# Kernel optimization log

Measured on AMD Instinct MI355X. Metric: run time of the kernel, lower is better.

The kernel has to match this reference:

```python
"""Hybrid bidirectional encoder trunk (DEPTH layers), run on two request groups with shared weights.

Each layer: h = RMSNorm(x); one combined input projection of h is partitioned into three parallel
head groups: (A) a multi-scale centred pooling mixer (4 channel groups, windows 2/4/8/16),
(B) bidirectional grouped-query self-attention with per-head RMS-normalised q/k and 2-D axial rotary
positions on a GRID_W-wide token grid, swept in 128-query blocks, and (C) 4-head cross-attention into
256 memory tokens. Every group has its own SiLU gate path from the same projection. Gated group outputs
are concatenated, passed through one output projection, RMS-normalised (sandwich norm) and added to x.

Inputs:  x_prompt (BATCH, SEQ, D_MODEL), x_sample (DEC_BATCH, DEC_SEQ, D_MODEL),
         mem_prompt (BATCH, 256, D_MODEL), mem_sample (DEC_BATCH, 256, D_MODEL), per-layer stacked weights.
Outputs: (y_prompt (BATCH, SEQ, D_MODEL), y_sample (DEC_BATCH, DEC_SEQ, D_MODEL)).
"""
import jax, jax.numpy as jnp
from jax import lax
import numpy as np

D_MODEL = 1024
BATCH = 16
SEQ = 2048
DEPTH = 2
DEC_BATCH = 4
DEC_SEQ = 4096

GRID_W = 64
N_MEM = 256
HEAD_DIM = 64
N_HEADS = 8
N_KV_HEADS = 2
ATTN_W = N_HEADS * HEAD_DIM
KV_W = N_KV_HEADS * HEAD_DIM
POOL_W = 256
POOL_WINDOWS = (2, 4, 8, 16)
POOL_GROUP = POOL_W // len(POOL_WINDOWS)
N_XHEADS = 4
XATTN_W = N_XHEADS * HEAD_DIM
MIX_W = POOL_W + ATTN_W + XATTN_W
IN_W = 2 * POOL_W + 2 * ATTN_W + 2 * KV_W + 2 * XATTN_W
Q_BLOCK = 128
ROPE_THETA = 10000.0
ROPE_PAIRS = HEAD_DIM // 4
EPS = 1e-6


def rms_norm(x, g):
    xf = x.astype(jnp.float32)
    y = xf * lax.rsqrt(jnp.mean(xf * xf, axis=-1, keepdims=True) + EPS)
    return (y * g.astype(jnp.float32)).astype(x.dtype)


def axial_rope(T):
    rows = T // GRID_W
    row = jnp.repeat(jnp.arange(rows), GRID_W).astype(jnp.float32)
    col = jnp.tile(jnp.arange(GRID_W), rows).astype(jnp.float32)
    freqs = ROPE_THETA ** (-jnp.arange(ROPE_PAIRS, dtype=jnp.float32) / ROPE_PAIRS)
    ang = jnp.stack([row[:, None] * freqs, col[:, None] * freqs], axis=1)
    return jnp.cos(ang), jnp.sin(ang)


def apply_rope(x, cos, sin):
    B, T, H, D = x.shape
    xr = x.astype(jnp.float32).reshape(B, T, H, 2, 2, ROPE_PAIRS)
    a, b = xr[..., 0, :], xr[..., 1, :]
    c, s = cos[None, :, None], sin[None, :, None]
    out = jnp.stack([a * c - b * s, b * c + a * s], axis=-2)
    return out.reshape(B, T, H, D).astype(x.dtype)


def multiscale_pool(u, pool_w, pool_scale):
    B, T, _ = u.shape
    uf = u.astype(jnp.float32)
    cs = jnp.concatenate([jnp.zeros((B, 1, POOL_W), jnp.float32), jnp.cumsum(uf, axis=1)], axis=1)
    t = jnp.arange(T)
    outs = []
    for g, w in enumerate(POOL_WINDOWS):
        lo = jnp.clip(t - w // 2, 0, T)
        hi = jnp.clip(t + w - w // 2, 0, T)
        sl = slice(g * POOL_GROUP, (g + 1) * POOL_GROUP)
        csg = cs[:, :, sl]
        cnt = (hi - lo).astype(jnp.float32)[None, :, None]
        mean = (jnp.take(csg, hi, axis=1) - jnp.take(csg, lo, axis=1)) / cnt
        d = (mean - uf[:, :, sl]).astype(u.dtype)
        outs.append(jnp.einsum('btc,cd->btd', d, pool_w[g]))
    return jnp.concatenate(outs, axis=-1) * pool_scale


def block_self_attention(q, k, v):
    B, T, H, D = q.shape
    G = H // N_KV_HEADS
    nb = T // Q_BLOCK
    qb = q.reshape(B, nb, Q_BLOCK, N_KV_HEADS, G, D).transpose(1, 0, 2, 3, 4, 5)
    scale = D ** -0.5

    def one_block(qblk):
        s = jnp.einsum('bqkgd,bskd->bkgqs', qblk, k, preferred_element_type=jnp.float32) * scale
        p = jax.nn.softmax(s, axis=-1)
        return jnp.einsum('bkgqs,bskd->bqkgd', p.astype(v.dtype), v)

    o = lax.map(one_block, qb)
    return o.transpose(1, 0, 2, 3, 4, 5).reshape(B, T, H * D)


def memory_attention(q, k, v):
    B, T, XH, D = q.shape
    s = jnp.einsum('bthd,bmhd->bhtm', q, k, preferred_element_type=jnp.float32) * (D ** -0.5)
    p = jax.nn.softmax(s, axis=-1)
    return jnp.einsum('bhtm,bmhd->bthd', p.astype(v.dtype), v).reshape(B, T, XH * D)


SPLITS = [int(i) for i in np.cumsum([POOL_W, POOL_W, ATTN_W, KV_W, KV_W, ATTN_W, XATTN_W])]


def hybrid_layer(x, mem, cos, sin, norm_pre, norm_post, w_in, pool_w, pool_scale,
                 q_norm, k_norm, mem_norm, w_mem_kv, w_out):
    B, T, _ = x.shape
    h = rms_norm(x, norm_pre)
    z = jnp.einsum('btd,de->bte', h, w_in)
    u_pool, g_pool, q, k, v, g_attn, q_x, g_x = jnp.split(z, SPLITS, axis=-1)

    pool_out = multiscale_pool(u_pool, pool_w, pool_scale) * jax.nn.silu(g_pool)

    q = apply_rope(rms_norm(q.reshape(B, T, N_HEADS, HEAD_DIM), q_norm), cos, sin)
    k = apply_rope(rms_norm(k.reshape(B, T, N_KV_HEADS, HEAD_DIM), k_norm), cos, sin)
    v = v.reshape(B, T, N_KV_HEADS, HEAD_DIM)
    attn_out = block_self_attention(q, k, v) * jax.nn.silu(g_attn)

    mh = rms_norm(mem, mem_norm)
    kv_m = jnp.einsum('bmd,de->bme', mh, w_mem_kv)
    k_m, v_m = jnp.split(kv_m, [XATTN_W], axis=-1)
    M = mem.shape[1]
    x_out = memory_attention(q_x.reshape(B, T, N_XHEADS, HEAD_DIM),
                             k_m.reshape(B, M, N_XHEADS, HEAD_DIM),
                             v_m.reshape(B, M, N_XHEADS, HEAD_DIM)) * jax.nn.silu(g_x)

    mix = jnp.concatenate([pool_out, attn_out, x_out], axis=-1)
    y = jnp.einsum('bte,ed->btd', mix, w_out)
    return x + rms_norm(y, norm_post)


def run_trunk(x, mem, norm_pre, norm_post, w_in, pool_w, pool_scale,
              q_norm, k_norm, mem_norm, w_mem_kv, w_out):
    cos, sin = axial_rope(x.shape[1])
    for l in range(DEPTH):
        x = hybrid_layer(x, mem, cos, sin, norm_pre[l], norm_post[l], w_in[l], pool_w[l], pool_scale[l],
                         q_norm[l], k_norm[l], mem_norm[l], w_mem_kv[l], w_out[l])
    return x


def setup_inputs(seed: int = 0) -> dict:
    key = jax.random.key(seed)
    ks = jax.random.split(key, 16)
    f32 = jnp.float32

    def gain(k, shape):
        return 1.0 + 0.02 * jax.random.normal(k, shape, f32)

    return {
        "x_prompt": jax.random.normal(ks[0], (BATCH, SEQ, D_MODEL), f32),
        "x_sample": jax.random.normal(ks[1], (DEC_BATCH, DEC_SEQ, D_MODEL), f32),
        "mem_prompt": jax.random.normal(ks[2], (BATCH, N_MEM, D_MODEL), f32),
        "mem_sample": jax.random.normal(ks[3], (DEC_BATCH, N_MEM, D_MODEL), f32),
        "norm_pre": gain(ks[4], (DEPTH, D_MODEL)),
        "norm_post": gain(ks[5], (DEPTH, D_MODEL)),
        "w_in": jax.random.normal(ks[6], (DEPTH, D_MODEL, IN_W), f32) * D_MODEL ** -0.5,
        "pool_w": jax.random.normal(ks[7], (DEPTH, len(POOL_WINDOWS), POOL_GROUP, POOL_GROUP), f32) * POOL_GROUP ** -0.5,
        "pool_scale": 1.0 + 0.1 * jax.random.normal(ks[8], (DEPTH, POOL_W), f32),
        "q_norm": gain(ks[9], (DEPTH, HEAD_DIM)),
        "k_norm": gain(ks[10], (DEPTH, HEAD_DIM)),
        "mem_norm": gain(ks[11], (DEPTH, D_MODEL)),
        "w_mem_kv": jax.random.normal(ks[12], (DEPTH, D_MODEL, 2 * XATTN_W), f32) * D_MODEL ** -0.5,
        "w_out": jax.random.normal(ks[13], (DEPTH, MIX_W, D_MODEL), f32) * MIX_W ** -0.5,
    }


def reference(x_prompt, x_sample, mem_prompt, mem_sample, norm_pre, norm_post, w_in, pool_w, pool_scale,
              q_norm, k_norm, mem_norm, w_mem_kv, w_out):
    y_prompt = run_trunk(x_prompt, mem_prompt, norm_pre, norm_post, w_in, pool_w, pool_scale,
                         q_norm, k_norm, mem_norm, w_mem_kv, w_out)
    y_sample = run_trunk(x_sample, mem_sample, norm_pre, norm_post, w_in, pool_w, pool_scale,
                         q_norm, k_norm, mem_norm, w_mem_kv, w_out)
    return (y_prompt, y_sample)
```

## Files before the change

### kernel.hip

```cpp
#include <hip/hip_runtime.h>
#include <hip/hip_cooperative_groups.h>
#include <stdint.h>
#include <cstdio>
namespace cg = cooperative_groups;

typedef unsigned short bf16_t;
typedef short bf16x8 __attribute__((ext_vector_type(8)));
typedef float f32x4 __attribute__((ext_vector_type(4)));
typedef float f32x16 __attribute__((ext_vector_type(16)));
typedef unsigned u32x4 __attribute__((ext_vector_type(4)));
typedef unsigned u32x2 __attribute__((ext_vector_type(2)));
typedef __bf16 bf16x2_t __attribute__((ext_vector_type(2)));
typedef float f32x2_t __attribute__((ext_vector_type(2)));
#define DI __device__ __forceinline__

constexpr int NTOK = 49152;
constexpr int NPROMPT = 32768;
constexpr int DM = 1024;
constexpr int INW = 2304;
constexpr int NMEMTOK = 5120;
constexpr int DEPTH = 2;
constexpr float EPS = 1e-6f;
constexpr float L2E = 1.4426950408889634f;

// ... 28 lines not shown
}
DI int opaque_tid() { int t = threadIdx.x; asm volatile("" : "+v"(t)); return t; }
DI void lds_barrier() { asm volatile("s_waitcnt lgkmcnt(0)\n\ts_barrier" ::: "memory"); }
DI float bflo(unsigned u) { return __uint_as_float(u << 16); }
DI float bfhi(unsigned u) { return __uint_as_float(u & 0xffff0000u); }
template <int CTRL> DI float dppf(float v) { return __uint_as_float(__builtin_amdgcn_update_dpp(0u, __float_as_uint(v), CTRL, 0xf, 0xf, true)); }
DI float x16_add(float v) { auto r = __builtin_amdgcn_permlane16_swap(__float_as_uint(v), __float_as_uint(v), false, false); return __uint_as_float(r[0]) + __uint_as_float(r[1]); }
DI float x32_add(float v) { auto r = __builtin_amdgcn_permlane32_swap(__float_as_uint(v), __float_as_uint(v), false, false); return __uint_as_float(r[0]) + __uint_as_float(r[1]); }
DI float x16_max(float v) { auto r = __builtin_amdgcn_permlane16_swap(__float_as_uint(v), __float_as_uint(v), false, false); return fmaxf(__uint_as_float(r[0]), __uint_as_float(r[1])); }
DI float x32_max(float v) { auto r = __builtin_amdgcn_permlane32_swap(__float_as_uint(v), __float_as_uint(v), false, false); return fmaxf(__uint_as_float(r[0]), __uint_as_float(r[1])); }
DI float wave_sum(float v) {
    v += dppf<0xB1>(v); v += dppf<0x4E>(v); v += dppf<0x141>(v); v += dppf<0x140>(v);
    v = x16_add(v); v = x32_add(v);
    return v;
}
DI float wave_max(float v) {
    v = fmaxf(v, dppf<0xB1>(v)); v = fmaxf(v, dppf<0x4E>(v)); v = fmaxf(v, dppf<0x141>(v)); v = fmaxf(v, dppf<0x140>(v));
    v = x16_max(v); v = x32_max(v);
    return v;
}
DI float xhalf_max(float v) {
    auto r = __builtin_amdgcn_permlane32_swap(__float_as_uint(v), __float_as_uint(v), false, false);
    return fmaxf(__uint_as_float(r[0]), __uint_as_float(r[1]));
}
DI float silu_f(float x) { return x * __builtin_amdgcn_rcpf(1.0f + __builtin_amdgcn_exp2f(-x * L2E)); }
DI f32x4 mfma16(bf16x8 a, bf16x8 b, f32x4 c) { return __builtin_amdgcn_mfma_f32_16x16x32_bf16(a, b, c, 0, 0, 0); }
DI f32x16 mfma32(bf16x8 a, bf16x8 b, f32x16 c) { return __builtin_amdgcn_mfma_f32_32x32x16_bf16(a, b, c, 0, 0, 0); }

DI void transpose_tile(const float* __restrict__ src, int ldn, bf16_t* __restrict__ dst, int ldk, int k0, int n0, unsigned char* smem) {
    float* tile = (float*)smem;
    const int tid = opaque_tid();
    __syncthreads();
#pragma unroll
    for (int i = 0; i < 2; ++i) {
        const int id = tid + 512 * i, r = id >> 4, c4 = id & 15;
        const f32x4 v = *(const f32x4*)(src + (size_t)(k0 + r) * ldn + n0 + c4 * 4);
        tile[r * 65 + c4 * 4 + 0] = v[0]; tile[r * 65 + c4 * 4 + 1] = v[1]; tile[r * 65 + c4 * 4 + 2] = v[2]; tile[r * 65 + c4 * 4 + 3] = v[3];
    }
    __syncthreads();
    {
        const int n = tid >> 3, kc = tid & 7;
        float v[8];
#pragma unroll
        for (int j = 0; j < 8; ++j) v[j] = tile[(kc * 8 + j) * 65 + n];
        u32x4 o; o.x = pk_bf16(v[0], v[1]); o.y = pk_bf16(v[2], v[3]); o.z = pk_bf16(v[4], v[5]); o.w = pk_bf16(v[6], v[7]);
        *(u32x4*)(dst + (size_t)(n0 + n) * ldk + k0 + kc * 8) = o;
    }
}

struct RowIn { f32x4 v[4]; };
DI RowIn rms_row_load(const float* __restrict__ src, int lane) {
    RowIn r;
#pragma unroll
    for (int j = 0; j < 4; ++j) r.v[j] = *(const f32x4*)(src + j * 256 + lane * 4);
    return r;
}
DI void rms_row_finish(const RowIn& in, const float* __restrict__ g, bf16_t* __restrict__ dst, int lane) {
    f32x4 v[4]; float ss = 0.f;
#pragma unroll
    for (int j = 0; j < 4; ++j) { v[j] = in.v[j]; ss += v[j][0] * v[j][0] + v[j][1] * v[j][1] + v[j][2] * v[j][2] + v[j][3] * v[j][3]; }
    ss = wave_sum(ss);
    const float r = rsqrtf(ss * (1.0f / 1024.0f) + EPS);
#pragma unroll
    for (int j = 0; j < 4; ++j) {
        const f32x4 gg = *(const f32x4*)(g + j * 256 + lane * 4);
        u32x2 o; o.x = pk_bf16(v[j][0] * r * gg[0], v[j][1] * r * gg[1]); o.y = pk_bf16(v[j][2] * r * gg[2], v[j][3] * r * gg[3]);
        *(u32x2*)(dst + j * 256 + lane * 4) = o;
    }
}

DI void rope_entry(int idx, float* table) {
    const int n = idx >> 4, pp = idx & 15;
    double fd = 1.0;
    for (int i = 0; i < pp; ++i) fd *= 0.5623413251903491;
    const float f = (float)fd;
    const float a = (float)n * f;
    double r = (double)a;
    const double k = rint(r * 0.15915494309189535);
    r -= k * 6.283185307179586;
    const double r2 = r * r;
    double sn = r, cs = 1.0, ts = r, tc = 1.0;
    for (int i = 1; i <= 16; ++i) {
        tc = -tc * r2 / (double)((2 * i - 1) * (2 * i));
        ts = -ts * r2 / (double)((2 * i) * (2 * i + 1));
        cs += tc; sn += ts;
    }
    table[idx * 2] = (float)cs; table[idx * 2 + 1] = (float)sn;
}

struct EpiArgs {
    bf16_t* C;
    bf16_t* VT;
    const float* qn; const float* kn; const float* rope;
};

DI int g8_lds_byte(int r, int c) { const int st = (r >> 4) * 2 + (c >> 5), rr = r & 15, cc = c & 31, ob = rr * 64 + cc * 2; return st * 1024 + (ob ^ (((ob >> 9) & 1) << 5)); }
DI void g8_stage_rc(int b, int& R, int& C) { const int st = b >> 10, sb = b & 1023, swz = sb ^ (((sb >> 9) & 1) << 5); R = (st >> 1) * 16 + (swz >> 6); C = (st & 1) * 32 + ((swz & 63) >> 1); }

DI const unsigned char* uniform_ptr(const void* p) {
    const unsigned long long v = (unsigned long long)p;
    const unsigned lo = __builtin_amdgcn_readfirstlane((unsigned)v), hi = __builtin_amdgcn_readfirstlane((unsigned)(v >> 32));
    return (const unsigned char*)(((unsigned long long)hi << 32) | lo);
}

template <int MODE>
DI void gemm_tile(const bf16_t* __restrict__ A, const bf16_t* __restrict__ Bt, int m0, int n0, const EpiArgs& e, unsigned char* smem,
                  bool prefetched, const bf16_t* __restrict__ nA, const bf16_t* __restrict__ nB, int nm0, int nn0) {
    constexpr int K = 1024, BK = 64, HALF = 128, HTB = 16384, nt = K / BK;
    const int tid = opaque_tid(), lane = tid & 63, wave = __builtin_amdgcn_readfirstlane(tid >> 6);
    const int wr = wave >> 2, wc = wave & 3, fr = lane & 15, fq = lane >> 4;
    int sR0, sC0, sR1, sC1;
    g8_stage_rc(tid * 16, sR0, sC0); g8_stage_rc(tid * 16 + 8192, sR1, sC1);
    const unsigned so0b = (unsigned)(sR0 * K + sC0) * 2u, so1b = (unsigned)(sR1 * K + sC1) * 2u;
    __attribute__((address_space(3))) unsigned char* lds = (__attribute__((address_space(3))) unsigned char*)smem;
#define G8_SA(b, h) (((b) * 2 + (h)) * HTB)
#define G8_SB(b, h) ((4 + (b) * 2 + (h)) * HTB)
#define G8_STAGE(POFF, BASE, br, kt) { const unsigned char* g_ = uniform_ptr((BASE) + (size_t)(br) * K + (kt) * BK); \
        __builtin_amdgcn_global_load_lds((const __attribute__((address_space(1))) unsigned*)(g_ + so0b), (__attribute__((address_space(3))) unsigned*)(lds + (POFF) + tid * 16), 16, 0, 0); \
        __builtin_amdgcn_global_load_lds((const __attribute__((address_space(1))) unsigned*)(g_ + so1b), (__attribute__((address_space(3))) unsigned*)(lds + (POFF) + tid * 16 + 8192), 16, 0, 0); }
    const int lane_off = (fr * 64 + fq * 16) ^ ((fr >> 3) << 5);
    const unsigned ldsA = (unsigned)(size_t)lds + (unsigned)(lane_off + wr * 8192);
    const unsigned ldsB = (unsigned)(size_t)lds + (unsigned)(lane_off + wc * 4096);
#define G8_DSR(dst, addr, OFF) asm volatile("ds_read_b128 %0, %1 offset:" #OFF : "=v"(dst) : "v"(addr))
#define G8_LDA(dst, b, h) { const unsigned a_ = ldsA + G8_SA(b, h); \
        G8_DSR(dst[0][0], a_, 0); G8_DSR(dst[0][1], a_, 1024); G8_DSR(dst[1][0], a_, 2048); G8_DSR(dst[1][1], a_, 3072); \
        G8_DSR(dst[2][0], a_, 4096); G8_DSR(dst[2][1], a_, 5120); G8_DSR(dst[3][0], a_, 6144); G8_DSR(dst[3][1], a_, 7168); }
#define G8_LDB(dst, b, h) { const unsigned a_ = ldsB + G8_SB(b, h); \
        G8_DSR(dst[0][0], a_, 0); G8_DSR(dst[0][1], a_, 1024); G8_DSR(dst[1][0], a_, 2048); G8_DSR(dst[1][1], a_, 3072); }
#define G8_TIE_A(AT) asm volatile("s_waitcnt lgkmcnt(0)" : "+v"(AT[0][0]), "+v"(AT[0][1]), "+v"(AT[1][0]), "+v"(AT[1][1]), "+v"(AT[2][0]), "+v"(AT[2][1]), "+v"(AT[3][0]), "+v"(AT[3][1]) :: "memory")
#define G8_TIE_B(BX) asm volatile("s_waitcnt lgkmcnt(0)" : "+v"(BX[0][0]), "+v"(BX[0][1]), "+v"(BX[1][0]), "+v"(BX[1][1]) :: "memory")
#define G8_MMA(ai, bj, AT, BX) { __builtin_amdgcn_s_setprio(1); \
        _Pragma("unroll") for (int m = 0; m < 4; ++m) _Pragma("unroll") for (int n = 0; n < 2; ++n) _Pragma("unroll") for (int k = 0; k < 2; ++k) \
            acc[ai][bj][m][n] = mfma16(BX[n][k], AT[m][k], acc[ai][bj][m][n]); \
        __builtin_amdgcn_s_setprio(0); }
#define G8_WV(n) asm volatile("s_waitcnt vmcnt(" #n ")" ::: "memory")
#define G8_WL(n) asm volatile("s_waitcnt lgkmcnt(" #n ")" ::: "memory")
#define G8_BAR __builtin_amdgcn_s_barrier()
#define G8_SCHED __builtin_amdgcn_sched_barrier(0)
    f32x4 acc[2][2][4][2];
#pragma unroll
    for (int a = 0; a < 2; ++a)
#pragma unroll
        for (int b = 0; b < 2; ++b)
#pragma unroll
            for (int m = 0; m < 4; ++m)
#pragma unroll
                for (int n = 0; n < 2; ++n) acc[a][b][m][n] = (f32x4){0.f, 0.f, 0.f, 0.f};
    bf16x8 At[4][2], B0[2][2], B1[2][2];
    if (!prefetched) {
        __syncthreads();
        G8_STAGE(G8_SB(0, 0), Bt, n0, 0); G8_STAGE(G8_SA(0, 0), A, m0, 0);
        G8_STAGE(G8_SB(0, 1), Bt, n0 + HALF, 0); G8_STAGE(G8_SA(0, 1), A, m0 + HALF, 0);
        if (wr == 1) G8_BAR;
        G8_WV(4); G8_BAR;
        G8_STAGE(G8_SB(1, 0), Bt, n0, 1); G8_STAGE(G8_SA(1, 0), A, m0, 1); G8_STAGE(G8_SB(1, 1), Bt, n0 + HALF, 1);
        G8_WV(6); G8_BAR;
    } else {
        G8_WV(0);
        if (wr == 1) G8_BAR;
        G8_BAR;
        G8_BAR;
    }
    for (int t = 0; t < nt - 2; t += 2) {
        G8_LDB(B0, 0, 0); G8_SCHED; G8_LDA(At, 0, 0); G8_STAGE(G8_SA(1, 1), A, m0 + HALF, t + 1);
        G8_WL(8); G8_BAR; G8_TIE_B(B0); G8_TIE_A(At); G8_MMA(0, 0, At, B0); G8_BAR; G8_SCHED;
        G8_LDB(B1, 0, 1); G8_STAGE(G8_SB(0, 0), Bt, n0, t + 2);
        G8_BAR; G8_TIE_B(B1); G8_MMA(0, 1, At, B1); G8_BAR;
        G8_LDA(At, 0, 1); G8_STAGE(G8_SA(0, 0), A, m0, t + 2);
        G8_BAR; G8_TIE_A(At); G8_MMA(1, 0, At, B0); G8_BAR; G8_SCHED;
        G8_STAGE(G8_SB(0, 1), Bt, n0 + HALF, t + 2);
        G8_WV(6); G8_BAR; G8_MMA(1, 1, At, B1); G8_BAR;
        G8_LDB(B0, 1, 0); G8_SCHED; G8_LDA(At, 1, 0); G8_STAGE(G8_SA(0, 1), A, m0 + HALF, t + 2);
        G8_WL(8); G8_BAR; G8_TIE_B(B0); G8_TIE_A(At); G8_MMA(0, 0, At, B0); G8_BAR; G8_SCHED;
        G8_LDB(B1, 1, 1); G8_STAGE(G8_SB(1, 0), Bt, n0, t + 3);
        G8_BAR; G8_TIE_B(B1); G8_MMA(0, 1, At, B1); G8_BAR;
        G8_LDA(At, 1, 1); G8_STAGE(G8_SA(1, 0), A, m0, t + 3);
        G8_BAR; G8_TIE_A(At); G8_MMA(1, 0, At, B0); G8_BAR; G8_SCHED;
        G8_STAGE(G8_SB(1, 1), Bt, n0 + HALF, t + 3);
        G8_WV(6); G8_BAR; G8_MMA(1, 1, At, B1); G8_BAR;
    }
    {
        G8_LDB(B0, 0, 0); G8_LDA(At, 0, 0); G8_STAGE(G8_SA(1, 1), A, m0 + HALF, nt - 1);
        G8_BAR; G8_TIE_B(B0); G8_TIE_A(At); G8_MMA(0, 0, At, B0); G8_BAR;
        G8_LDB(B1, 0, 1); G8_BAR; G8_TIE_B(B1); G8_MMA(0, 1, At, B1); G8_BAR;
        G8_LDA(At, 0, 1); G8_WV(4); G8_BAR; G8_TIE_A(At); G8_MMA(1, 0, At, B0); G8_MMA(1, 1, At, B1); G8_BAR;
    }
    {
        G8_LDB(B0, 1, 0); G8_LDA(At, 1, 0); G8_WV(2); G8_BAR; G8_TIE_B(B0); G8_TIE_A(At); G8_MMA(0, 0, At, B0); G8_BAR;
        G8_LDB(B1, 1, 1); G8_WV(0); G8_BAR; G8_TIE_B(B1); G8_MMA(0, 1, At, B1); G8_BAR;
        G8_LDA(At, 1, 1); G8_BAR; G8_TIE_A(At); G8_MMA(1, 0, At, B0); G8_MMA(1, 1, At, B1); G8_BAR;
    }
    if (wr == 0) G8_BAR;
    if (nA != nullptr) {
        G8_STAGE(G8_SB(0, 0), nB, nn0, 0); G8_STAGE(G8_SA(0, 0), nA, nm0, 0);
        G8_STAGE(G8_SB(0, 1), nB, nn0 + HALF, 0); G8_STAGE(G8_SA(0, 1), nA, nm0 + HALF, 0);
        G8_STAGE(G8_SB(1, 0), nB, nn0, 1); G8_STAGE(G8_SA(1, 0), nA, nm0, 1); G8_STAGE(G8_SB(1, 1), nB, nn0 + HALF, 1);
    }
    __builtin_amdgcn_sched_barrier(0);
#undef G8_SA
#undef G8_SB
#undef G8_STAGE
#undef G8_LDA
#undef G8_LDB
#undef G8_DSR
#undef G8_TIE_A
#undef G8_TIE_B
#undef G8_MMA
#undef G8_WV
#undef G8_WL
#undef G8_BAR
#undef G8_SCHED

    const int tid_e = opaque_tid(), wave_e = __builtin_amdgcn_readfirstlane(tid_e >> 6);
    const int wr_e = wave_e >> 2, wc_e = wave_e & 3, fr_e = tid_e & 15, fq_e = (tid_e >> 4) & 3;
    const int tok_w = m0 + wr_e * 64 + fr_e;
    const int col_w = n0 + wc_e * 32 + 4 * fq_e;
    if (MODE == 1) {
#pragma unroll
        for (int ai = 0; ai < 2; ++ai)
#pragma unroll
            for (int m = 0; m < 4; ++m) {
                bf16_t* rowp = e.C + (size_t)(tok_w + ai * 128 + m * 16) * 1024 + col_w;
#pragma unroll
                for (int bj = 0; bj < 2; ++bj)
#pragma unroll
                    for (int n = 0; n < 2; ++n) {
                        const f32x4 v = acc[ai][bj][m][n];
                        u32x2 o; o.x = pk_bf16(v[0], v[1]); o.y = pk_bf16(v[2], v[3]);
                        *(u32x2*)(rowp + bj * 128 + n * 16) = o;
                    }
            }
    } else if (MODE == 2) {
        if (n0 == 0) {
#pragma unroll
            for (int ai = 0; ai < 2; ++ai)
#pragma unroll
                for (int m = 0; m < 4; ++m) {
                    bf16_t* rowp = e.C + (size_t)(tok_w + ai * 128 + m * 16) * 256 + col_w;
#pragma unroll
                    for (int bj = 0; bj < 2; ++bj)
#pragma unroll
                        for (int n = 0; n < 2; ++n) {
                            const f32x4 v = acc[ai][bj][m][n];
                            u32x2 o; o.x = pk_bf16(v[0], v[1]); o.y = pk_bf16(v[2], v[3]);
                            *(u32x2*)(rowp + bj * 128 + n * 16) = o;
                        }
                }
        } else {
#pragma unroll
            for (int ai = 0; ai < 2; ++ai)
#pragma unroll
                for (int m = 0; m < 4; ++m) {
                    const int mt = tok_w + ai * 128 + m * 16, b = mt >> 8, mm = mt & 255;
#pragma unroll
                    for (int bj = 0; bj < 2; ++bj)
#pragma unroll
                        for (int n = 0; n < 2; ++n) {
                            const int f = (col_w - 256) + bj * 128 + n * 16, hx = f >> 6, d = f & 63;
                            bf16_t* bp = e.VT + ((size_t)(b * 4 + hx) * 64 + d) * 256 + mm;
#pragma unroll
                            for (int j = 0; j < 4; ++j) bp[(size_t)j * 256] = (bf16_t)(pk_bf16(acc[ai][bj][m][n][j], 0.f) & 0xffffu);
                        }
                }
        }
    } else {
        const bool has_qk = (n0 >= 512 && n0 < 1152);
        float* ssx = (float*)(smem + 3 * 16384);
        if (has_qk) {
#pragma unroll
            for (int ai = 0; ai < 2; ++ai)
#pragma unroll
                for (int bj = 0; bj < 2; ++bj)
#pragma unroll
                    for (int m = 0; m < 4; ++m) {
                        float ss = 0.f;
#pragma unroll
                        for (int n = 0; n < 2; ++n)
#pragma unroll
                            for (int j = 0; j < 4; ++j) ss += acc[ai][bj][m][n][j] * acc[ai][bj][m][n][j];
                        ss = x16_add(ss); ss = x32_add(ss);
                        if (fq_e == 0) ssx[((wave_e * 2 + ai) * 2 + bj) * 64 + m * 16 + fr_e] = ss;
                    }
            __syncthreads();
        }
#pragma unroll
        for (int bj = 0; bj < 2; ++bj) {
            const int cb = n0 + bj * 128 + wc_e * 32;
            const int c64 = cb & ~63;
            if (c64 >= 512 && c64 < 1152) {
                const bool isq = c64 < 1024;
                const float* gn = (isq ? e.qn : e.kn) + (wc_e & 1) * 32 + 4 * fq_e;
                const float osc = isq ? 0.125f * L2E : 1.0f;
                const f32x4 g0 = *(const f32x4*)(gn), g1 = *(const f32x4*)(gn + 16);
#pragma unroll
                for (int ai = 0; ai < 2; ++ai)
#pragma unroll
                    for (int m = 0; m < 4; ++m) {
                        const int tok = tok_w + ai * 128 + m * 16;
                        const float ss = ssx[((wave_e * 2 + ai) * 2 + bj) * 64 + m * 16 + fr_e] + ssx[(((wave_e ^ 1) * 2 + ai) * 2 + bj) * 64 + m * 16 + fr_e];
                        const float rinv = rsqrtf(ss * (1.0f / 64.0f) + EPS);
                        const int t = (tok < NPROMPT) ? (tok & 2047) : (tok & 4095);
                        const int ridx = (wc_e & 1) ? (t & 63) : (t >> 6);
                        const f32x4* rt = (const f32x4*)(e.rope + (ridx * 16 + 4 * fq_e) * 2);
                        const f32x4 r01 = rt[0], r23 = rt[1];
                        const float rc[4] = {r01[0], r01[2], r23[0], r23[2]}, rs[4] = {r01[1], r01[3], r23[1], r23[3]};
                        float oa[4], ob[4];
#pragma unroll
                        for (int j = 0; j < 4; ++j) {
                            const float a = acc[ai][bj][m][0][j] * rinv * g0[j], b = acc[ai][bj][m][1][j] * rinv * g1[j];
                            oa[j] = (a * rc[j] - b * rs[j]) * osc; ob[j] = (b * rc[j] + a * rs[j]) * osc;
                        }
                        bf16_t* rowp = e.C + (size_t)tok * INW + cb + 4 * fq_e;
                        u32x2 w0, w1; w0.x = pk_bf16(oa[0], oa[1]); w0.y = pk_bf16(oa[2], oa[3]); w1.x = pk_bf16(ob[0], ob[1]); w1.y = pk_bf16(ob[2], ob[3]);
                        *(u32x2*)(rowp) = w0; *(u32x2*)(rowp + 16) = w1;
                    }
            } else if (c64 >= 1152 && c64 < 1280) {
#pragma unroll
                for (int ai = 0; ai < 2; ++ai)
#pragma unroll
                    for (int m = 0; m < 4; ++m) {
                        const int tok = tok_w + ai * 128 + m * 16;
#pragma unroll
                        for (int n = 0; n < 2; ++n) {
                            const int f = cb + n * 16 + 4 * fq_e - 1152, kvh = f >> 6, d = f & 63;
                            bf16_t* bp; size_t T;
                            if (tok < NPROMPT) { const int b = tok >> 11, t = tok & 2047; T = 2048; bp = e.VT + ((size_t)(b * 2 + kvh) * 64 + d) * 2048 + t; }
                            else { const int b = (tok - NPROMPT) >> 12, t = tok & 4095; T = 4096; bp = e.VT + (size_t)NPROMPT * 128 + ((size_t)(b * 2 + kvh) * 64 + d) * 4096 + t; }
#pragma unroll
                            for (int j = 0; j < 4; ++j) bp[(size_t)j * T] = (bf16_t)(pk_bf16(acc[ai][bj][m][n][j], 0.f) & 0xffffu);
                        }
                    }
            } else {
                const int kind = (c64 < 256) ? 0 : ((c64 >= 1792 && c64 < 2048) ? 2 : 1);
#pragma unroll
                for (int ai = 0; ai < 2; ++ai)
#pragma unroll
                    for (int m = 0; m < 4; ++m) {
                        bf16_t* rowp = e.C + (size_t)(tok_w + ai * 128 + m * 16) * INW + cb + 4 * fq_e;
#pragma unroll
                        for (int n = 0; n < 2; ++n) {
                            float v[4];
#pragma unroll
                            for (int j = 0; j < 4; ++j) { const float x = acc[ai][bj][m][n][j]; v[j] = (kind == 0) ? x : ((kind == 2) ? x * (0.125f * L2E) : silu_f(x)); }
                            u32x2 o; o.x = pk_bf16(v[0], v[1]); o.y = pk_bf16(v[2], v[3]);
                            *(u32x2*)(rowp + n * 16) = o;
                        }
                    }
            }
        }
    }
}

#define SB_() __builtin_amdgcn_sched_barrier(0)
#define KFRAG(KS, KB) (*(const bf16x8*)(kp + (KB) * 4096 + k_off + ((((KS) * 2 + h) ^ kswz) << 4)))
#define VFRAG(KK, DB) (*(const bf16x8*)(vp + (DB) * 4096 + v_off + ((((KK) * 2 + h) ^ vswz) << 4)))
#define EXP4(S, I0) { _Pragma("unroll") for (int i_ = (I0); i_ < (I0) + 4; ++i_) { S[i_] = __builtin_amdgcn_exp2f(S[i_] - mb); rs += S[i_]; } }
#define EXP4F(S, I0) { f32x2_t a_ = {S[(I0)], S[(I0) + 1]}, b_ = {S[(I0) + 2], S[(I0) + 3]}; \
        a_ = a_ - (f32x2_t){mb, mb}; b_ = b_ - (f32x2_t){mb, mb}; \
        S[(I0)] = __builtin_amdgcn_exp2f(a_.x); S[(I0) + 1] = __builtin_amdgcn_exp2f(a_.y); S[(I0) + 2] = __builtin_amdgcn_exp2f(b_.x); S[(I0) + 3] = __builtin_amdgcn_exp2f(b_.y); \
        rs2 += (f32x2_t){S[(I0)], S[(I0) + 1]} + (f32x2_t){S[(I0) + 2], S[(I0) + 3]}; }
#define EXPQ(S, I0) { if (FIXM) EXP4F(S, I0) else EXP4(S, I0) }
#define PACK8(S, I0) ({ u32x4 t_; t_.x = pk_bf16(S[(I0)], S[(I0) + 1]); t_.y = pk_bf16(S[(I0) + 2], S[(I0) + 3]); t_.z = pk_bf16(S[(I0) + 4], S[(I0) + 5]); t_.w = pk_bf16(S[(I0) + 6], S[(I0) + 7]); __builtin_bit_cast(bf16x8, t_); })
DI float max8(const f32x16& s, int i0, float mx) {
    mx = fmaxf(fmaxf(mx, s[i0]), s[i0 + 1]); mx = fmaxf(fmaxf(mx, s[i0 + 2]), s[i0 + 3]);
    mx = fmaxf(fmaxf(mx, s[i0 + 4]), s[i0 + 5]); mx = fmaxf(fmaxf(mx, s[i0 + 6]), s[i0 + 7]);
    return mx;
}
#define EXP2F(S, I0) { S[(I0)] = __builtin_amdgcn_exp2f(S[(I0)]); S[(I0) + 1] = __builtin_amdgcn_exp2f(S[(I0) + 1]); rs += S[(I0)] + S[(I0) + 1]; \
        asm volatile("" : "+v"(S[(I0)]), "+v"(S[(I0) + 1]), "+v"(rs)); }
#define PIN1(X) asm volatile("" : "+v"(X))
template <bool DO_PV, bool DO_QK>
DI void attn_step_fix(f32x16& s0, f32x16& s1, f32x16& n0, f32x16& n1, const bf16x8 (&pp)[4], bf16x8 (&pc)[4],
                      f32x16& o0, f32x16& o1, const float m, float& lsum, const bf16x8 (&qf)[4],
                      const unsigned char* kp, const unsigned char* vp, int k_off, int kswz, int v_off, int vswz, int h) {
    bf16x8 va0, vb0, va1, vb1, va2, vb2, va3, vb3, ka0, kb0, ka1, kb1, ka2, kb2, ka3, kb3;
    float rs = 0.f;
    if (DO_PV) { va0 = VFRAG(0, 0); vb0 = VFRAG(0, 1); va1 = VFRAG(1, 0); vb1 = VFRAG(1, 1); }
    EXP2F(s0, 0);  if (DO_PV) { o0 = mfma32(va0, pp[0], o0); va2 = VFRAG(2, 0); vb2 = VFRAG(2, 1); } SB_();
    EXP2F(s0, 2);  if (DO_PV) { o1 = mfma32(vb0, pp[0], o1); va3 = VFRAG(3, 0); vb3 = VFRAG(3, 1); } SB_();
    EXP2F(s0, 4);  if (DO_PV) { o0 = mfma32(va1, pp[1], o0); } if (DO_QK) { ka0 = KFRAG(0, 0); kb0 = KFRAG(0, 1); } SB_();
    EXP2F(s0, 6);  if (DO_PV) { o1 = mfma32(vb1, pp[1], o1); } if (DO_QK) { ka1 = KFRAG(1, 0); kb1 = KFRAG(1, 1); } SB_();
    EXP2F(s0, 8);  if (DO_PV) { o0 = mfma32(va2, pp[2], o0); } SB_();
    EXP2F(s0, 10); if (DO_PV) { o1 = mfma32(vb2, pp[2], o1); } pc[0] = PACK8(s0, 0); PIN1(pc[0]); SB_();
    EXP2F(s0, 12); if (DO_PV) { o0 = mfma32(va3, pp[3], o0); } SB_();
    EXP2F(s0, 14); if (DO_PV) { o1 = mfma32(vb3, pp[3], o1); } SB_();
    EXP2F(s1, 0);  if (DO_QK) { n0 = mfma32(ka0, qf[0], (f32x16){0.f, 0.f, 0.f, 0.f, 0.f, 0.f, 0.f, 0.f, 0.f, 0.f, 0.f, 0.f, 0.f, 0.f, 0.f, 0.f}); ka2 = KFRAG(2, 0); kb2 = KFRAG(2, 1); } pc[1] = PACK8(s0, 8); PIN1(pc[1]); SB_();
    EXP2F(s1, 2);  if (DO_QK) { n1 = mfma32(kb0, qf[0], (f32x16){0.f, 0.f, 0.f, 0.f, 0.f, 0.f, 0.f, 0.f, 0.f, 0.f, 0.f, 0.f, 0.f, 0.f, 0.f, 0.f}); ka3 = KFRAG(3, 0); kb3 = KFRAG(3, 1); } SB_();
    EXP2F(s1, 4);  if (DO_QK) { n0 = mfma32(ka1, qf[1], n0); } SB_();
    EXP2F(s1, 6);  if (DO_QK) { n1 = mfma32(kb1, qf[1], n1); } SB_();
    EXP2F(s1, 8);  if (DO_QK) { n0 = mfma32(ka2, qf[2], n0); } pc[2] = PACK8(s1, 0); PIN1(pc[2]); SB_();
    EXP2F(s1, 10); if (DO_QK) { n1 = mfma32(kb2, qf[2], n1); } SB_();
    EXP2F(s1, 12); if (DO_QK) { n0 = mfma32(ka3, qf[3], n0); } SB_();
    EXP2F(s1, 14); if (DO_QK) { n1 = mfma32(kb3, qf[3], n1); } pc[3] = PACK8(s1, 8); PIN1(pc[3]);
    lsum += rs;
    SB_();
}
template <bool DO_PV, bool DO_QK, bool FIXM>
DI void attn_step(f32x16& s0, f32x16& s1, f32x16& n0, f32x16& n1, const bf16x8 (&pp)[4], bf16x8 (&pc)[4],
                  f32x16& o0, f32x16& o1, float& m, float& lsum, const bf16x8 (&qf)[4],
// ... 478 lines not shown
        if (ph == 0) {
            for (int i = bid; i < 1928; i += nb) {
                if (i < 1152) { const int l = i / 576, j = i % 576, kt = j / 36, ntile = j % 36;
                    transpose_tile(p.w_in + (size_t)l * DM * INW, INW, WIN + (size_t)l * INW * DM, DM, kt * 64, ntile * 64, smem);
                } else if (i < 1664) { const int ii = i - 1152, l = ii / 256, j = ii % 256, kt = j / 16, ntile = j % 16;
                    transpose_tile(p.w_out + (size_t)l * DM * DM, DM, WOUT + (size_t)l * DM * DM, DM, kt * 64, ntile * 64, smem);
                } else if (i < 1920) { const int ii = i - 1664, l = ii / 128, j = ii % 128, kt = j / 8, ntile = j % 8;
                    transpose_tile(p.w_mem_kv + (size_t)l * DM * 512, 512, WMEM + (size_t)l * 512 * DM, DM, kt * 64, ntile * 64, smem);
                } else { const int ii = i - 1920;
                    transpose_tile(p.pool_w + (size_t)ii * 4096, 64, PW + (size_t)ii * 4096, 64, 0, 0, smem);
                }
            }
            {
                const int tid = opaque_tid(), lane = tid & 63, wave = tid >> 6;
                constexpr int NR = NTOK + 2 * NMEMTOK;
                auto desc = [&](int i, const float*& src, const float*& g, bf16_t*& dst) {
                    if (i < NTOK) { src = (i < NPROMPT) ? p.x_prompt + (size_t)i * DM : p.x_sample + (size_t)(i - NPROMPT) * DM; g = p.norm_pre; dst = H + (size_t)i * DM; }
                    else { const int ii = i - NTOK, l = ii / NMEMTOK, mt = ii % NMEMTOK;
                           src = (mt < 4096) ? p.mem_prompt + (size_t)mt * DM : p.mem_sample + (size_t)(mt - 4096) * DM; g = p.mem_norm + l * DM; dst = MH + ((size_t)l * NMEMTOK + mt) * DM; }
                };
                int i = bid * 8 + wave;
                if (i < NR) {
                    const float *s, *g; bf16_t* d; desc(i, s, g, d);
                    RowIn cur = rms_row_load(s, lane);
                    for (; i < NR; i += nb * 8) {
                        const int in = (i + nb * 8 < NR) ? i + nb * 8 : NR - 1;
                        const float *s2, *g2; bf16_t* d2; desc(in, s2, g2, d2);
                        const RowIn nxt = rms_row_load(s2, lane);
                        rms_row_finish(cur, g, d, lane);
                        cur = nxt; g = g2; d = d2;
                    }
                }
            }
            { const int tid = opaque_tid(); for (int i = bid * 512 + tid; i < 1024; i += nb * 512) rope_entry(i, ROPE); }
        } else {
            const int l = (ph - 1) >> 2, sub = (ph - 1) & 3;
            if (sub == 0) {
                EpiArgs e; e.C = Z; e.VT = VT; e.qn = p.q_norm + l * 64; e.kn = p.k_norm + l * 64; e.rope = ROPE;
                const bf16_t* Wl = WIN + (size_t)l * INW * DM;
                EpiArgs e2; e2.C = KM + (size_t)l * NMEMTOK * 256; e2.VT = VMT + (size_t)l * NMEMTOK * 256; e2.qn = nullptr; e2.kn = nullptr; e2.rope = nullptr;
                const bf16_t* Wm = WMEM + (size_t)l * 512 * DM;
                const bf16_t* Am = MH + (size_t)l * NMEMTOK * DM;
                auto tile1 = [&](int i, const bf16_t*& ta, const bf16_t*& tb, int& tm0, int& tn0) {
                    if (i < 1728) {
                        const int j = i >> 3, mg = j / 72, rem = j % 72;
                        tm0 = ((i & 7) * 24 + mg * 8 + (rem & 7)) * 256; tn0 = (rem >> 3) * 256; ta = H; tb = Wl;
                    } else { const int j = i - 1728; tm0 = (j >> 1) * 256; tn0 = (j & 1) * 256; ta = Am; tb = Wm; }
                };
                bool pre = false;
                for (int i = bid; i < 1728 + 40; i += nb) {
                    const bf16_t *ta, *tb, *na = nullptr, *nbp = nullptr; int tm0, tn0, xm = 0, xn = 0;
                    tile1(i, ta, tb, tm0, tn0);
                    if (i + nb < 1728 + 40) tile1(i + nb, na, nbp, xm, xn);
                    if (i < 1728) gemm_tile<0>(ta, tb, tm0, tn0, e, smem, pre, na, nbp, xm, xn);
                    else gemm_tile<2>(ta, tb, tm0, tn0, e2, smem, pre, na, nbp, xm, xn);
                    pre = (na != nullptr);
                }
            } else if (sub == 1) {
                const int lane = opaque_tid() & 63;
                float gq = fabsf(p.q_norm[l * 64 + lane]), gk = fabsf(p.k_norm[l * 64 + lane]);
                gq = wave_max(gq); gk = wave_max(gk);
                const float mfix = 8.0f * gq * gk * 1.02f * L2E;
                const bool fixm = mfix < 28.0f;
                for (int i = bid; i < 3072; i += nb) {
                    if (i < 1536) {
                        int b, kvh, j, T; size_t tok0, vtb;
                        if (i < 512) { const int R = i >> 8, ip = i & 255, grp = ip & 7; j = R * 32 + (ip >> 3); b = grp >> 1; kvh = grp & 1; T = 4096;
                            tok0 = (size_t)NPROMPT + (size_t)b * 4096; vtb = (size_t)NPROMPT * 128 + ((size_t)(b * 2 + kvh) * 64) * 4096; }
                        else { const int ii = i - 512, R = ii >> 8, ip = ii & 255, grp = R * 8 + (ip & 7); j = ip >> 3; b = grp >> 1; kvh = grp & 1; T = 2048;
                            tok0 = (size_t)b * 2048; vtb = ((size_t)(b * 2 + kvh) * 64) * 2048; }
                        const int qblk = j >> 2, head = kvh * 4 + (j & 3);
                        const size_t q0 = tok0 + (size_t)qblk * 256;
                        if (fixm) attn_item<true>(Z + q0 * INW + 512 + head * 64, INW, Z + tok0 * INW + 1024 + kvh * 64, INW, VT + vtb, T, T,
                                  MIX + q0 * 1024 + 256 + head * 64, Z + q0 * INW + 1280 + head * 64, smem, mfix);
                        else attn_item<false>(Z + q0 * INW + 512 + head * 64, INW, Z + tok0 * INW + 1024 + kvh * 64, INW, VT + vtb, T, T,
                                  MIX + q0 * 1024 + 256 + head * 64, Z + q0 * INW + 1280 + head * 64, smem, 0.f);
                    } else if (i < 2304) {
                        const int ii = i - 1536, qb = ii >> 2, hx = ii & 3;
                        const size_t q0 = (size_t)qb * 256;
                        const int b = (q0 < NPROMPT) ? (int)(q0 >> 11) : 16 + (int)((q0 - NPROMPT) >> 12);
cross_item(Z + q0 * INW + 1792 + hx * 64, KM + ((size_t)l * NMEMTOK + (size_t)b * 256) * 256 + hx * 64,
                                   VMT + (size_t)l * NMEMTOK * 256 + ((size_t)(b * 4 + hx) * 64) * 256,
                                   MIX + q0 * 1024 + 768 + hx * 64, Z + q0 * INW + 2048 + hx * 64, smem);
                    } else {
                        pool_item(Z, PW + (size_t)l * 4 * 4096, p.pool_scale + l * 256, MIX, (i - 2304) * 64, smem);
                    }
                }
            } else if (sub == 2) {
                EpiArgs e; e.C = H; e.VT = nullptr; e.qn = nullptr; e.kn = nullptr; e.rope = nullptr;
                const bf16_t* Wl = WOUT + (size_t)l * DM * DM;
                auto tile2 = [&](int i, int& tm0, int& tn0) {
                    const int j = i >> 3, mg = j >> 5, rem = j & 31;
                    tm0 = ((i & 7) * 24 + mg * 8 + (rem & 7)) * 256; tn0 = (rem >> 3) * 256;
                };
                bool pre = false;
                for (int i = bid; i < 768; i += nb) {
                    int tm0, tn0, xm = 0, xn = 0; tile2(i, tm0, tn0);
                    const bool more = (i + nb < 768);
                    if (more) tile2(i + nb, xm, xn);
                    gemm_tile<1>(MIX, Wl, tm0, tn0, e, smem, pre, more ? MIX : nullptr, Wl, xm, xn);
                    pre = more;
                }
            } else {
                const bool last = (l == DEPTH - 1);
                auto xsrc = [&](int i) -> const float* {
                    return (l == 0) ? ((i < NPROMPT) ? p.x_prompt + (size_t)i * DM : p.x_sample + (size_t)(i - NPROMPT) * DM) : p.out + (size_t)i * DM; };
                const int tid = opaque_tid(), lane = tid & 63, wave = tid >> 6;
                int i = bid * 8 + wave;
                if (i < NTOK) {
                    PostIn cur = post_row_load(xsrc(i), H + (size_t)i * DM, lane);
                    for (; i < NTOK; i += nb * 8) {
                        const int in = (i + nb * 8 < NTOK) ? i + nb * 8 : i;
                        const PostIn nxt = post_row_load(xsrc(in), H + (size_t)in * DM, lane);
                        post_row_finish(cur, H + (size_t)i * DM, p.norm_post + l * DM, p.norm_pre + (last ? l : l + 1) * DM, p.out + (size_t)i * DM, last, lane);
                        cur = nxt;
                    }
                }
            }
        }
        if (ph + 1 < p.phase_end) xcd_barrier(xb);
    }
}

extern "C" void kernel_launch(void* const* d_in, const int* in_sizes, int n_in, void* d_out, int out_size, void* d_ws, size_t ws_size,
                              hipStream_t stream) {
    static int grid_blocks = 0;
    if (!grid_blocks) {
        int dev = 0, cus = 0, per_cu = 0;
        hipGetDevice(&dev);
        hipDeviceGetAttribute(&cus, hipDeviceAttributeMultiprocessorCount, dev);
        hipOccupancyMaxActiveBlocksPerMultiprocessor(&per_cu, fwd_megakernel, 512, 0);
        if (per_cu > 1) per_cu = 1;
        if (per_cu < 1) per_cu = 1;
        grid_blocks = cus * per_cu;
    }
    Params p{};
    p.x_prompt = (const float*)d_in[0]; p.x_sample = (const float*)d_in[1]; p.mem_prompt = (const float*)d_in[2]; p.mem_sample = (const float*)d_in[3];
    p.norm_pre = (const float*)d_in[4]; p.norm_post = (const float*)d_in[5]; p.w_in = (const float*)d_in[6]; p.pool_w = (const float*)d_in[7];
    p.pool_scale = (const float*)d_in[8]; p.q_norm = (const float*)d_in[9]; p.k_norm = (const float*)d_in[10]; p.mem_norm = (const float*)d_in[11];
    p.w_mem_kv = (const float*)d_in[12]; p.w_out = (const float*)d_in[13];
    p.out = (float*)d_out; p.ws = (unsigned char*)d_ws;
    p.phase_begin = 0; p.phase_end = 1 + 4 * DEPTH;
    if (ws_size < WS_TOTAL) { fprintf(stderr, "workspace too small: %zu < %zu\n", ws_size, (size_t)WS_TOTAL); return; }
    hipMemsetAsync((unsigned char*)d_ws + OFF_BAR, 0, BAR_BYTES, stream);
    void* args[] = {&p};
    hipError_t e = hipLaunchCooperativeKernel((void*)fwd_megakernel, dim3(grid_blocks), dim3(512), args, 0, stream);
    if (e != hipSuccess) fprintf(stderr, "cooperative launch failed: %s (grid %d)\n", hipGetErrorString(e), grid_blocks);
}
```

Baseline: 1.725 ms.

## Permute B-tile rows at staging so GEMM epilogues emit 16-byte stores

```diff
diff --git a/kernel.hip b/kernel.hip
--- a/kernel.hip
+++ b/kernel.hip
@@ -104,7 +104,7 @@
 DI RowIn rms_row_load(const float* __restrict__ src, int lane) {
     RowIn r;
 #pragma unroll
-    for (int j = 0; j < 4; ++j) r.v[j] = *(const f32x4*)(src + j * 256 + lane * 4);
+    for (int j = 0; j < 2; ++j) { r.v[2 * j] = *(const f32x4*)(src + j * 512 + lane * 8); r.v[2 * j + 1] = *(const f32x4*)(src + j * 512 + lane * 8 + 4); }
     return r;
 }
 DI void rms_row_finish(const RowIn& in, const float* __restrict__ g, bf16_t* __restrict__ dst, int lane) {
@@ -114,10 +114,13 @@
     ss = wave_sum(ss);
     const float r = rsqrtf(ss * (1.0f / 1024.0f) + EPS);
 #pragma unroll
-    for (int j = 0; j < 4; ++j) {
-        const f32x4 gg = *(const f32x4*)(g + j * 256 + lane * 4);
-        u32x2 o; o.x = pk_bf16(v[j][0] * r * gg[0], v[j][1] * r * gg[1]); o.y = pk_bf16(v[j][2] * r * gg[2], v[j][3] * r * gg[3]);
-        *(u32x2*)(dst + j * 256 + lane * 4) = o;
+    for (int j = 0; j < 2; ++j) {
+        const f32x4 g0 = *(const f32x4*)(g + j * 512 + lane * 8), g1 = *(const f32x4*)(g + j * 512 + lane * 8 + 4);
+        const f32x4 a = v[2 * j], b = v[2 * j + 1];
+        u32x4 o;
+        o.x = pk_bf16(a[0] * r * g0[0], a[1] * r * g0[1]); o.y = pk_bf16(a[2] * r * g0[2], a[3] * r * g0[3]);
+        o.z = pk_bf16(b[0] * r * g1[0], b[1] * r * g1[1]); o.w = pk_bf16(b[2] * r * g1[2], b[3] * r * g1[3]);
+        *(u32x4*)(dst + j * 512 + lane * 8) = o;
     }
 }
 
@@ -157,16 +160,22 @@
 
 template <int MODE>
 DI void gemm_tile(const bf16_t* __restrict__ A, const bf16_t* __restrict__ Bt, int m0, int n0, const EpiArgs& e, unsigned char* smem,
-                  bool prefetched, const bf16_t* __restrict__ nA, const bf16_t* __restrict__ nB, int nm0, int nn0) {
+                  bool prefetched, const bf16_t* __restrict__ nA, const bf16_t* __restrict__ nB, int nm0, int nn0, bool nperm) {
     constexpr int K = 1024, BK = 64, HALF = 128, HTB = 16384, nt = K / BK;
     const int tid = opaque_tid(), lane = tid & 63, wave = __builtin_amdgcn_readfirstlane(tid >> 6);
     const int wr = wave >> 2, wc = wave & 3, fr = lane & 15, fq = lane >> 4;
     int sR0, sC0, sR1, sC1;
     g8_stage_rc(tid * 16, sR0, sC0); g8_stage_rc(tid * 16 + 8192, sR1, sC1);
     const unsigned so0b = (unsigned)(sR0 * K + sC0) * 2u, so1b = (unsigned)(sR1 * K + sC1) * 2u;
+    const bool perm = (MODE == 1) ? true : ((MODE == 2) ? (n0 == 0) : !(n0 >= 512 && n0 < 1152));
     __attribute__((address_space(3))) unsigned char* lds = (__attribute__((address_space(3))) unsigned char*)smem;
 #define G8_SA(b, h) (((b) * 2 + (h)) * HTB)
 #define G8_SB(b, h) ((4 + (b) * 2 + (h)) * HTB)
+#define G8_PERMOFF(SO) ({ const unsigned R_ = (SO) >> 11, rho_ = R_ & 31u, i_ = rho_ & 15u; const unsigned p_ = 8u * (i_ >> 2) + 4u * (rho_ >> 4) + (i_ & 3u); (SO) + (p_ - rho_) * 2048u; })
+#define G8_STAGE_B(POFF, BASE, br, kt, PERM) { const unsigned char* g_ = uniform_ptr((BASE) + (size_t)(br) * K + (kt) * BK); \
+        const unsigned b0_ = (PERM) ? G8_PERMOFF(so0b) : so0b, b1_ = (PERM) ? G8_PERMOFF(so1b) : so1b; \
+        __builtin_amdgcn_global_load_lds((const __attribute__((address_space(1))) unsigned*)(g_ + b0_), (__attribute__((address_space(3))) unsigned*)(lds + (POFF) + tid * 16), 16, 0, 0); \
+        __builtin_amdgcn_global_load_lds((const __attribute__((address_space(1))) unsigned*)(g_ + b1_), (__attribute__((address_space(3))) unsigned*)(lds + (POFF) + tid * 16 + 8192), 16, 0, 0); }
 #define G8_STAGE(POFF, BASE, br, kt) { const unsigned char* g_ = uniform_ptr((BASE) + (size_t)(br) * K + (kt) * BK); \
         __builtin_amdgcn_global_load_lds((const __attribute__((address_space(1))) unsigned*)(g_ + so0b), (__attribute__((address_space(3))) unsigned*)(lds + (POFF) + tid * 16), 16, 0, 0); \
         __builtin_amdgcn_global_load_lds((const __attribute__((address_space(1))) unsigned*)(g_ + so1b), (__attribute__((address_space(3))) unsigned*)(lds + (POFF) + tid * 16 + 8192), 16, 0, 0); }
@@ -201,11 +210,11 @@
     bf16x8 At[4][2], B0[2][2], B1[2][2];
     if (!prefetched) {
         __syncthreads();
-        G8_STAGE(G8_SB(0, 0), Bt, n0, 0); G8_STAGE(G8_SA(0, 0), A, m0, 0);
-        G8_STAGE(G8_SB(0, 1), Bt, n0 + HALF, 0); G8_STAGE(G8_SA(0, 1), A, m0 + HALF, 0);
+        G8_STAGE_B(G8_SB(0, 0), Bt, n0, 0, perm); G8_STAGE(G8_SA(0, 0), A, m0, 0);
+        G8_STAGE_B(G8_SB(0, 1), Bt, n0 + HALF, 0, perm); G8_STAGE(G8_SA(0, 1), A, m0 + HALF, 0);
         if (wr == 1) G8_BAR;
         G8_WV(4); G8_BAR;
-        G8_STAGE(G8_SB(1, 0), Bt, n0, 1); G8_STAGE(G8_SA(1, 0), A, m0, 1); G8_STAGE(G8_SB(1, 1), Bt, n0 + HALF, 1);
+        G8_STAGE_B(G8_SB(1, 0), Bt, n0, 1, perm); G8_STAGE(G8_SA(1, 0), A, m0, 1); G8_STAGE_B(G8_SB(1, 1), Bt, n0 + HALF, 1, perm);
         G8_WV(6); G8_BAR;
     } else {
         G8_WV(0);
@@ -216,19 +225,19 @@
     for (int t = 0; t < nt - 2; t += 2) {
         G8_LDB(B0, 0, 0); G8_SCHED; G8_LDA(At, 0, 0); G8_STAGE(G8_SA(1, 1), A, m0 + HALF, t + 1);
         G8_WL(8); G8_BAR; G8_TIE_B(B0); G8_TIE_A(At); G8_MMA(0, 0, At, B0); G8_BAR; G8_SCHED;
-        G8_LDB(B1, 0, 1); G8_STAGE(G8_SB(0, 0), Bt, n0, t + 2);
+        G8_LDB(B1, 0, 1); G8_STAGE_B(G8_SB(0, 0), Bt, n0, t + 2, perm);
         G8_BAR; G8_TIE_B(B1); G8_MMA(0, 1, At, B1); G8_BAR;
         G8_LDA(At, 0, 1); G8_STAGE(G8_SA(0, 0), A, m0, t + 2);
         G8_BAR; G8_TIE_A(At); G8_MMA(1, 0, At, B0); G8_BAR; G8_SCHED;
-        G8_STAGE(G8_SB(0, 1), Bt, n0 + HALF, t + 2);
+        G8_STAGE_B(G8_SB(0, 1), Bt, n0 + HALF, t + 2, perm);
         G8_WV(6); G8_BAR; G8_MMA(1, 1, At, B1); G8_BAR;
         G8_LDB(B0, 1, 0); G8_SCHED; G8_LDA(At, 1, 0); G8_STAGE(G8_SA(0, 1), A, m0 + HALF, t + 2);
         G8_WL(8); G8_BAR; G8_TIE_B(B0); G8_TIE_A(At); G8_MMA(0, 0, At, B0); G8_BAR; G8_SCHED;
-        G8_LDB(B1, 1, 1); G8_STAGE(G8_SB(1, 0), Bt, n0, t + 3);
+        G8_LDB(B1, 1, 1); G8_STAGE_B(G8_SB(1, 0), Bt, n0, t + 3, perm);
         G8_BAR; G8_TIE_B(B1); G8_MMA(0, 1, At, B1); G8_BAR;
         G8_LDA(At, 1, 1); G8_STAGE(G8_SA(1, 0), A, m0, t + 3);
         G8_BAR; G8_TIE_A(At); G8_MMA(1, 0, At, B0); G8_BAR; G8_SCHED;
-        G8_STAGE(G8_SB(1, 1), Bt, n0 + HALF, t + 3);
+        G8_STAGE_B(G8_SB(1, 1), Bt, n0 + HALF, t + 3, perm);
         G8_WV(6); G8_BAR; G8_MMA(1, 1, At, B1); G8_BAR;
     }
     {
@@ -244,14 +253,16 @@
     }
     if (wr == 0) G8_BAR;
     if (nA != nullptr) {
-        G8_STAGE(G8_SB(0, 0), nB, nn0, 0); G8_STAGE(G8_SA(0, 0), nA, nm0, 0);
-        G8_STAGE(G8_SB(0, 1), nB, nn0 + HALF, 0); G8_STAGE(G8_SA(0, 1), nA, nm0 + HALF, 0);
-        G8_STAGE(G8_SB(1, 0), nB, nn0, 1); G8_STAGE(G8_SA(1, 0), nA, nm0, 1); G8_STAGE(G8_SB(1, 1), nB, nn0 + HALF, 1);
+        G8_STAGE_B(G8_SB(0, 0), nB, nn0, 0, nperm); G8_STAGE(G8_SA(0, 0), nA, nm0, 0);
+        G8_STAGE_B(G8_SB(0, 1), nB, nn0 + HALF, 0, nperm); G8_STAGE(G8_SA(0, 1), nA, nm0 + HALF, 0);
+        G8_STAGE_B(G8_SB(1, 0), nB, nn0, 1, nperm); G8_STAGE(G8_SA(1, 0), nA, nm0, 1); G8_STAGE_B(G8_SB(1, 1), nB, nn0 + HALF, 1, nperm);
     }
     __builtin_amdgcn_sched_barrier(0);
 #undef G8_SA
 #undef G8_SB
 #undef G8_STAGE
+#undef G8_STAGE_B
+#undef G8_PERMOFF
 #undef G8_LDA
 #undef G8_LDB
 #undef G8_DSR
@@ -267,20 +278,19 @@
     const int wr_e = wave_e >> 2, wc_e = wave_e & 3, fr_e = tid_e & 15, fq_e = (tid_e >> 4) & 3;
     const int tok_w = m0 + wr_e * 64 + fr_e;
     const int col_w = n0 + wc_e * 32 + 4 * fq_e;
+    const int col_p = n0 + wc_e * 32 + 8 * fq_e;
     if (MODE == 1) {
 #pragma unroll
         for (int ai = 0; ai < 2; ++ai)
 #pragma unroll
             for (int m = 0; m < 4; ++m) {
-                bf16_t* rowp = e.C + (size_t)(tok_w + ai * 128 + m * 16) * 1024 + col_w;
-#pragma unroll
-                for (int bj = 0; bj < 2; ++bj)
-#pragma unroll
-                    for (int n = 0; n < 2; ++n) {
-                        const f32x4 v = acc[ai][bj][m][n];
-                        u32x2 o; o.x = pk_bf16(v[0], v[1]); o.y = pk_bf16(v[2], v[3]);
-                        *(u32x2*)(rowp + bj * 128 + n * 16) = o;
-                    }
+                bf16_t* rowp = e.C + (size_t)(tok_w + ai * 128 + m * 16) * 1024 + col_p;
+#pragma unroll
+                for (int bj = 0; bj < 2; ++bj) {
+                    const f32x4 v0 = acc[ai][bj][m][0], v1 = acc[ai][bj][m][1];
+                    u32x4 o; o.x = pk_bf16(v0[0], v0[1]); o.y = pk_bf16(v0[2], v0[3]); o.z = pk_bf16(v1[0], v1[1]); o.w = pk_bf16(v1[2], v1[3]);
+                    *(u32x4*)(rowp + bj * 128) = o;
+                }
             }
     } else if (MODE == 2) {
         if (n0 == 0) {
@@ -288,15 +298,13 @@
             for (int ai = 0; ai < 2; ++ai)
 #pragma unroll
                 for (int m = 0; m < 4; ++m) {
-                    bf16_t* rowp = e.C + (size_t)(tok_w + ai * 128 + m * 16) * 256 + col_w;
-#pragma unroll
-                    for (int bj = 0; bj < 2; ++bj)
-#pragma unroll
-                        for (int n = 0; n < 2; ++n) {
-                            const f32x4 v = acc[ai][bj][m][n];
-                            u32x2 o; o.x = pk_bf16(v[0], v[1]); o.y = pk_bf16(v[2], v[3]);
-                            *(u32x2*)(rowp + bj * 128 + n * 16) = o;
-                        }
+                    bf16_t* rowp = e.C + (size_t)(tok_w + ai * 128 + m * 16) * 256 + col_p;
+#pragma unroll
+                    for (int bj = 0; bj < 2; ++bj) {
+                        const f32x4 v0 = acc[ai][bj][m][0], v1 = acc[ai][bj][m][1];
+                        u32x4 o; o.x = pk_bf16(v0[0], v0[1]); o.y = pk_bf16(v0[2], v0[3]); o.z = pk_bf16(v1[0], v1[1]); o.w = pk_bf16(v1[2], v1[3]);
+                        *(u32x4*)(rowp + bj * 128) = o;
+                    }
                 }
         } else {
 #pragma unroll
@@ -388,15 +396,14 @@
                 for (int ai = 0; ai < 2; ++ai)
 #pragma unroll
                     for (int m = 0; m < 4; ++m) {
-                        bf16_t* rowp = e.C + (size_t)(tok_w + ai * 128 + m * 16) * INW + cb + 4 * fq_e;
-#pragma unroll
-                        for (int n = 0; n < 2; ++n) {
-                            float v[4];
-#pragma unroll
-                            for (int j = 0; j < 4; ++j) { const float x = acc[ai][bj][m][n][j]; v[j] = (kind == 0) ? x : ((kind == 2) ? x * (0.125f * L2E) : silu_f(x)); }
-                            u32x2 o; o.x = pk_bf16(v[0], v[1]); o.y = pk_bf16(v[2], v[3]);
-                            *(u32x2*)(rowp + n * 16) = o;
-                        }
+                        bf16_t* rowp = e.C + (size_t)(tok_w + ai * 128 + m * 16) * INW + cb + 8 * fq_e;
+                        float v[8];
+#pragma unroll
+                        for (int n = 0; n < 2; ++n)
+#pragma unroll
+                            for (int j = 0; j < 4; ++j) { const float x = acc[ai][bj][m][n][j]; v[4 * n + j] = (kind == 0) ? x : ((kind == 2) ? x * (0.125f * L2E) : silu_f(x)); }
+                        u32x4 o; o.x = pk_bf16(v[0], v[1]); o.y = pk_bf16(v[2], v[3]); o.z = pk_bf16(v[4], v[5]); o.w = pk_bf16(v[6], v[7]);
+                        *(u32x4*)(rowp) = o;
                     }
             }
         }
@@ -981,8 +988,9 @@
                     const bf16_t *ta, *tb, *na = nullptr, *nbp = nullptr; int tm0, tn0, xm = 0, xn = 0;
                     tile1(i, ta, tb, tm0, tn0);
                     if (i + nb < 1728 + 40) tile1(i + nb, na, nbp, xm, xn);
-                    if (i < 1728) gemm_tile<0>(ta, tb, tm0, tn0, e, smem, pre, na, nbp, xm, xn);
-                    else gemm_tile<2>(ta, tb, tm0, tn0, e2, smem, pre, na, nbp, xm, xn);
+                    const bool nperm = (i + nb < 1728) ? !(xn >= 512 && xn < 1152) : (xn == 0);
+                    if (i < 1728) gemm_tile<0>(ta, tb, tm0, tn0, e, smem, pre, na, nbp, xm, xn, nperm);
+                    else gemm_tile<2>(ta, tb, tm0, tn0, e2, smem, pre, na, nbp, xm, xn, nperm);
                     pre = (na != nullptr);
                 }
             } else if (sub == 1) {
@@ -1027,7 +1035,7 @@
                     int tm0, tn0, xm = 0, xn = 0; tile2(i, tm0, tn0);
                     const bool more = (i + nb < 768);
                     if (more) tile2(i + nb, xm, xn);
-                    gemm_tile<1>(MIX, Wl, tm0, tn0, e, smem, pre, more ? MIX : nullptr, Wl, xm, xn);
+                    gemm_tile<1>(MIX, Wl, tm0, tn0, e, smem, pre, more ? MIX : nullptr, Wl, xm, xn, true);
                     pre = more;
                 }
             } else {
```

Measured after the change: 1.710 ms. Within noise of the previous version (-0.9%).
